# Kernel optimization log

Hardware: AMD Instinct MI355X
Metric: run time of the kernel (lower is better)

Reference implementation:

```python
"""Hybrid bidirectional encoder trunk (parallel gated branches) applied to two request groups with shared weights.

Inputs:  x_prompt (BATCH, SEQ, D_MODEL), x_sample (DEC_BATCH, DEC_SEQ, D_MODEL), per-layer weights stacked on a leading DEPTH axis.
Outputs: (y_prompt (BATCH, SEQ, D_MODEL), y_sample (DEC_BATCH, DEC_SEQ, D_MODEL)).

Per layer: RMSNorm -> one combined input projection whose columns are split among
  (A) bidirectional HGRN2 gated linear recurrence with state expansion (chunkwise form), and
  (B) differential attention with partial rotary (theta 500000, first quarter of each head dim),
  plus the two per-channel sigmoid merge gates; each branch is projected to D_MODEL, merged by its
  sigmoid gate, then one output projection and a residual add; RMSNorm -> squared-ReLU MLP -> residual.
One final RMSNorm after the stack.
"""
import math
import jax, jax.numpy as jnp
from jax import lax
import numpy as np

D_MODEL = 1024
BATCH = 8
SEQ = 2048
DEPTH = 1
DEC_BATCH = 8
DEC_SEQ = 8192

HG_HEADS = 4
HG_HEAD_DIM = 128
HG_WIDTH = HG_HEADS * HG_HEAD_DIM
HG_CHUNK = 64
HG_SCALE = HG_HEAD_DIM ** -0.5
DA_HEADS = 4
DA_HEAD_DIM = 64
DA_V_DIM = 2 * DA_HEAD_DIM
DA_QK_WIDTH = DA_HEADS * 2 * DA_HEAD_DIM
DA_V_WIDTH = DA_HEADS * DA_V_DIM
DA_SCALE = DA_HEAD_DIM ** -0.5
Q_BLOCK = 128
ROT_DIM = DA_HEAD_DIM // 4
ROPE_THETA = 500000.0
D_FF = 4 * D_MODEL
NORM_EPS = 1e-6
SUBLN_EPS = 1e-5
IN_SIZES = (DA_QK_WIDTH, DA_QK_WIDTH, DA_V_WIDTH,
            HG_WIDTH, HG_WIDTH, HG_WIDTH, HG_WIDTH, HG_WIDTH,
            D_MODEL, D_MODEL)
IN_WIDTH = 3 * 512 + 5 * HG_WIDTH + 2 * D_MODEL


F32 = jnp.float32


def _rmsnorm(x, g, eps=NORM_EPS):
    xf = x.astype(F32)
    y = xf * lax.rsqrt(jnp.mean(xf * xf, axis=-1, keepdims=True) + eps) * g.astype(F32)
    return y.astype(x.dtype)


def _gla_chunkwise(q, k, v, log_f):
    """S_t = diag(f_t) S_{t-1} + k_t v_t^T ; o_t = S_t^T q_t, chunkwise. q,k,log_f: (B,H,T,dk); v: (B,H,T,dv)."""
    B, H, T, dk = q.shape
    dv = v.shape[-1]
    n = T // HG_CHUNK

    def chunks(a):
        return a.reshape(B, H, n, HG_CHUNK, a.shape[-1]).transpose(2, 0, 1, 3, 4)

    qc, kc, vc = chunks(q), chunks(k), chunks(v)
    gc = jnp.cumsum(chunks(log_f), axis=3)
    mask = jnp.tril(jnp.ones((HG_CHUNK, HG_CHUNK), dtype=bool))[:, :, None]

    def step(S, inp):
        q_, k_, v_, g_ = inp
        diff = g_[:, :, :, None, :] - g_[:, :, None, :, :]
        decay = jnp.exp(jnp.where(mask, diff, -jnp.inf))
        a = jnp.einsum('bhtk,bhsk,bhtsk->bhts', q_, k_, decay)
        o = (jnp.einsum('bhts,bhsv->bhtv', a, v_)
             + jnp.einsum('bhtk,bhkv->bhtv', q_ * jnp.exp(g_), S))
        g_last = g_[:, :, -1:, :]
        S = (S * jnp.exp(g_last[:, :, 0, :])[..., None]
             + jnp.einsum('bhsk,bhsv->bhkv', k_ * jnp.exp(g_last - g_), v_))
        return S, o

    S0 = jnp.zeros((B, H, dk, dv), F32)
    _, o = lax.scan(step, S0, (qc, kc, vc, gc))
    return o.transpose(1, 2, 0, 3, 4).reshape(B, H, T, dv)


def _partial_rotary(x, pos):
    """Rotary (half-split) on the first ROT_DIM dims of the last axis. x: (B,H,T,d), pos: (T,)."""
    half = ROT_DIM // 2
    inv_freq = ROPE_THETA ** (-jnp.arange(0, ROT_DIM, 2, dtype=F32) / ROT_DIM)
    ang = pos[:, None] * inv_freq[None, :]
    cos, sin = jnp.cos(ang), jnp.sin(ang)
    x1, x2, xp = x[..., :half], x[..., half:ROT_DIM], x[..., ROT_DIM:]
    return jnp.concatenate([x1 * cos - x2 * sin, x2 * cos + x1 * sin, xp], axis=-1)


def _diff_attention(q, k, v, lam):
    """q,k: (B,2H,T,d) with head h components at 2h,2h+1; v: (B,H,T,2d). Bidirectional, 128-query blocks."""
    B, H2, T, d = q.shape
    H = H2 // 2
    nb = T // Q_BLOCK
    qb = q.reshape(B, H2, nb, Q_BLOCK, d).transpose(2, 0, 1, 3, 4)

    def block(qi):
        s = jnp.einsum('bhqd,bhkd->bhqk', qi, k) * DA_SCALE
        p = jax.nn.softmax(s, axis=-1).reshape(B, H, 2, Q_BLOCK, T)
        w = p[:, :, 0] - lam * p[:, :, 1]
        return jnp.einsum('bhqk,bhkv->bhqv', w, v)

    o = lax.map(block, qb)
    return o.transpose(1, 2, 0, 3, 4).reshape(B, H, T, v.shape[-1])


def _layer(x, pos, lidx, norm1, w_in, hg_lb_logits, hg_norm, w_hg_branch,
           lq1, lk1, lq2, lk2, da_subln, w_da_branch, w_out, norm2, w_mlp_in, w_mlp_out):
    B, T, _ = x.shape
    h = _rmsnorm(x, norm1)
    u = h @ w_in
    offs = np.cumsum(np.array(IN_SIZES))[:-1].tolist()
    q_da, k_da, v_da, q_hg, f_fw, f_bw, i_hg, g_hg, gate_hg, gate_da = jnp.split(u, offs, axis=-1)

    lb = jnp.cumsum(jax.nn.softmax(hg_lb_logits.astype(F32), axis=1), axis=1)[:, lidx]
    ff = lb[0] + (1.0 - lb[0]) * jax.nn.sigmoid(f_fw.astype(F32))
    fb = lb[1] + (1.0 - lb[1]) * jax.nn.sigmoid(f_bw.astype(F32))

    def heads(a):
        return a.reshape(B, T, HG_HEADS, HG_HEAD_DIM).transpose(0, 2, 1, 3)

    def rev(a):
        return jnp.flip(a, axis=2)

    q = heads(jax.nn.silu(q_hg.astype(F32)) * HG_SCALE)
    i = heads(i_hg.astype(F32))
    ff, fb = heads(ff), heads(fb)
    o = _gla_chunkwise(jnp.concatenate([q, rev(q)], axis=1),
                       jnp.concatenate([1.0 - ff, rev(1.0 - fb)], axis=1),
                       jnp.concatenate([i, rev(i)], axis=1),
                       jnp.concatenate([jnp.log(ff), rev(jnp.log(fb))], axis=1))
    o = o[:, :HG_HEADS] + rev(o[:, HG_HEADS:])
    o = _rmsnorm(o.transpose(0, 2, 1, 3), hg_norm.reshape(HG_HEADS, HG_HEAD_DIM))
    o = o.reshape(B, T, HG_WIDTH) * jax.nn.silu(g_hg.astype(F32))
    y_hg = o.astype(x.dtype) @ w_hg_branch

    lam_init = 0.8 - 0.6 * math.exp(-0.3 * lidx)
    lam = (jnp.exp(jnp.sum(lq1.astype(F32) * lk1.astype(F32)))
           - jnp.exp(jnp.sum(lq2.astype(F32) * lk2.astype(F32))) + lam_init)
    qa = q_da.astype(F32).reshape(B, T, 2 * DA_HEADS, DA_HEAD_DIM).transpose(0, 2, 1, 3)
    ka = k_da.astype(F32).reshape(B, T, 2 * DA_HEADS, DA_HEAD_DIM).transpose(0, 2, 1, 3)
    va = v_da.astype(F32).reshape(B, T, DA_HEADS, DA_V_DIM).transpose(0, 2, 1, 3)
    oa = _diff_attention(_partial_rotary(qa, pos), _partial_rotary(ka, pos), va, lam)
    oa = _rmsnorm(oa, da_subln, SUBLN_EPS) * (1.0 - lam_init)
    oa = oa.transpose(0, 2, 1, 3).reshape(B, T, DA_V_WIDTH)
    y_da = oa.astype(x.dtype) @ w_da_branch

    m = (jax.nn.sigmoid(gate_hg.astype(F32)) * y_hg.astype(F32)
         + jax.nn.sigmoid(gate_da.astype(F32)) * y_da.astype(F32))
    x = x + m.astype(x.dtype) @ w_out

    h2 = _rmsnorm(x, norm2)
    x = x + jnp.square(jax.nn.relu(h2 @ w_mlp_in)) @ w_mlp_out
    return x


def _trunk(x, norm1, w_in, hg_lb_logits, hg_norm, w_hg_branch, da_lambda_q1, da_lambda_k1,
           da_lambda_q2, da_lambda_k2, da_subln, w_da_branch, w_out, norm2, w_mlp_in,
           w_mlp_out, final_norm):
    pos = jnp.arange(x.shape[1], dtype=F32)
    for l in range(DEPTH):
        x = _layer(x, pos, l, norm1[l], w_in[l], hg_lb_logits, hg_norm[l], w_hg_branch[l],
                   da_lambda_q1[l], da_lambda_k1[l], da_lambda_q2[l], da_lambda_k2[l],
                   da_subln[l], w_da_branch[l], w_out[l], norm2[l], w_mlp_in[l], w_mlp_out[l])
    return _rmsnorm(x, final_norm)


def setup_inputs(seed: int = 0) -> dict:
    key = jax.random.key(seed)
    ks = jax.random.split(key, 18)

    def nrm(k, shape, scale):
        return jax.random.normal(k, shape, F32) * scale

    return {
        'x_prompt': nrm(ks[0], (BATCH, SEQ, D_MODEL), 1.0),
        'x_sample': nrm(ks[1], (DEC_BATCH, DEC_SEQ, D_MODEL), 1.0),
        'norm1': 1.0 + nrm(ks[2], (DEPTH, D_MODEL), 0.02),
        'w_in': nrm(ks[3], (DEPTH, D_MODEL, IN_WIDTH), D_MODEL ** -0.5),
        'hg_lb_logits': nrm(ks[4], (2, DEPTH + 1, HG_WIDTH), 1.0),
        'hg_norm': 1.0 + nrm(ks[5], (DEPTH, HG_WIDTH), 0.02),
        'w_hg_branch': nrm(ks[6], (DEPTH, HG_WIDTH, D_MODEL), HG_WIDTH ** -0.5),
        'da_lambda_q1': nrm(ks[7], (DEPTH, DA_HEAD_DIM), 0.1),
        'da_lambda_k1': nrm(ks[8], (DEPTH, DA_HEAD_DIM), 0.1),
        'da_lambda_q2': nrm(ks[9], (DEPTH, DA_HEAD_DIM), 0.1),
        'da_lambda_k2': nrm(ks[10], (DEPTH, DA_HEAD_DIM), 0.1),
        'da_subln': 1.0 + nrm(ks[11], (DEPTH, DA_V_DIM), 0.02),
        'w_da_branch': nrm(ks[12], (DEPTH, DA_V_WIDTH, D_MODEL), DA_V_WIDTH ** -0.5),
        'w_out': nrm(ks[13], (DEPTH, D_MODEL, D_MODEL), D_MODEL ** -0.5),
        'norm2': 1.0 + nrm(ks[14], (DEPTH, D_MODEL), 0.02),
        'w_mlp_in': nrm(ks[15], (DEPTH, D_MODEL, D_FF), D_MODEL ** -0.5),
        'w_mlp_out': nrm(ks[16], (DEPTH, D_FF, D_MODEL), D_FF ** -0.5),
        'final_norm': 1.0 + nrm(ks[17], (D_MODEL,), 0.02),
    }


def reference(x_prompt, x_sample, norm1, w_in, hg_lb_logits, hg_norm, w_hg_branch,
              da_lambda_q1, da_lambda_k1, da_lambda_q2, da_lambda_k2, da_subln, w_da_branch,
              w_out, norm2, w_mlp_in, w_mlp_out, final_norm):
    y_prompt = _trunk(x_prompt, norm1, w_in, hg_lb_logits, hg_norm, w_hg_branch, da_lambda_q1,
                      da_lambda_k1, da_lambda_q2, da_lambda_k2, da_subln, w_da_branch, w_out,
                      norm2, w_mlp_in, w_mlp_out, final_norm)
    y_sample = _trunk(x_sample, norm1, w_in, hg_lb_logits, hg_norm, w_hg_branch, da_lambda_q1,
                      da_lambda_k1, da_lambda_q2, da_lambda_k2, da_subln, w_da_branch, w_out,
                      norm2, w_mlp_in, w_mlp_out, final_norm)
    return (y_prompt, y_sample)
```

## Files before the change

kernel.hip:

```cpp
#include <hip/hip_runtime.h>
#include <hip/hip_cooperative_groups.h>
#include <cstdio>
#include <cstdint>
namespace cg = cooperative_groups;
namespace pg8 {
#define PG8_LAS __attribute__((address_space(3)))
typedef unsigned short bf16_t;
typedef short bf16x8 __attribute__((ext_vector_type(8)));
typedef float f32x4 __attribute__((ext_vector_type(4)));
typedef unsigned u32x4 __attribute__((ext_vector_type(4)));
constexpr int BM = 256, BK = 64, HALF = 128, HTB = HALF * BK * 2  , STAGE_BYTES = 8 * HTB, NXCD = 8, WGM = 8;

__host__ __device__ __forceinline__ int lds_byte(int r, int c) { const int st = (r >> 4) * 2 + (c >> 5), rr = r & 15, cc = c & 31, ob = rr * 64 + cc * 2; return st * 1024 + (ob ^ (((ob >> 9) & 1) << 5)); }
__host__ __device__ __forceinline__ void stage_rc(int b, int& R, int& C) { const int st = b / 1024, sb = b % 1024, swz = sb ^ (((sb >> 9) & 1) << 5); R = (st >> 1) * 16 + swz / 64; C = (st & 1) * 32 + (swz % 64) / 2; }
__host__ __device__ __forceinline__ int perm32(int rho) { const int n = rho >> 4, i = rho & 15; return 8 * (i >> 2) + 4 * n + (i & 3); }

struct Unit { int pm, pn; };
struct Gemm { const bf16_t* A; const bf16_t* Bt; int M, N, K; };

struct StaticOrder {
    int nM, nN, nwg, G, c;
    __host__ __device__ void init(int M, int N, int G_, int c_) { nM = M / BM; nN = N / BM; nwg = nM * nN; G = G_; c = c_; }
    __host__ __device__ bool next(int i, Unit& u) const {
        const long L = (long)i * G + c; if (L >= nwg) return false;
// ... 97 lines not shown
        }
        if constexpr (ALIGN_EPI) { if (wr == 0) PG8_BAR; }
        if constexpr (!Epi::AFTER_DRAIN) { E(acc, cur, wr, wc, fr, fq); S.done(cur); }
        if (!has_next) break;
#pragma unroll
        for (int a = 0; a < 2; ++a)
#pragma unroll
            for (int b = 0; b < 2; ++b)
#pragma unroll
                for (int m = 0; m < 4; ++m)
#pragma unroll
                    for (int n = 0; n < 2; ++n) acc[a][b][m][n] = (f32x4){0.f, 0.f, 0.f, 0.f};
        cur = nxt; cA = nA; cB = nB; ++ui;
        if constexpr (ALIGN_EPI) { if (wr == 1) PG8_BAR; }
    }
    PG8_WAIT_V(0);
    if constexpr (!ALIGN_EPI) { if (wr == 0) PG8_BAR; }
    PG8_BAR;
    if constexpr (Epi::AFTER_DRAIN) { E.fused(acc, cur, wr, wc, fr, fq, lds, wid, lane); S.done(cur); }
#undef PG8_SA
#undef PG8_SB
#undef PG8_STAGE
#undef PG8_LDA
#undef PG8_LDB
#undef PG8_MMA
#undef PG8_WAIT_V
#undef PG8_WAIT_L
#undef PG8_BAR
#undef PG8_SCHED
}
}

constexpr int DM = 1024, TP = 2048, TS = 8192, MP = 8 * TP, MS = 8 * TS, M = MP + MS;
constexpr int INW = 6144, DFF = 4096;
constexpr size_t MiB = 1u << 20;
constexpr size_t WS_CTL = 0, WS_ROPE = 1 * MiB, WS_PART = 2 * MiB, WS_W = 8 * MiB, WS_XN = 40 * MiB, WS_OHF = 40 * MiB, WS_OHB = 120 * MiB;
constexpr size_t WS_Q = 200 * MiB, WS_K = 280 * MiB, WS_V = 360 * MiB, WS_QH = 440 * MiB, WS_I = 520 * MiB, WS_G = 600 * MiB, WS_F = 680 * MiB;
constexpr size_t WS_MB = 280 * MiB, WS_HID = 200 * MiB, WS_END = 1000 * MiB;
constexpr size_t W_IN = 0, W_HG = (size_t)INW * DM, W_DA = W_HG + 512 * 1024, W_OUT = W_DA + 512 * 1024, W_M1 = W_OUT + 1024 * 1024, W_M2 = W_M1 + (size_t)DFF * DM;
constexpr int LDS_BYTES = 147456;
constexpr float LOG2E = 1.4426950408889634f;
constexpr float C2 = 0.125f * LOG2E;
constexpr float HG_SCALE = 0.08838834764831845f;

#define LAS __attribute__((address_space(3)))
typedef unsigned short bf16_t;
typedef short bf16x8 __attribute__((ext_vector_type(8)));
typedef short s16x4 __attribute__((ext_vector_type(4)));
typedef float f32x4 __attribute__((ext_vector_type(4)));
typedef float f32x16 __attribute__((ext_vector_type(16)));
typedef unsigned u32x4 __attribute__((ext_vector_type(4)));
typedef unsigned u32x2 __attribute__((ext_vector_type(2)));

__device__ __forceinline__ unsigned cvtpk(float lo, float hi) { return pg8::cvt_pk_bf16(lo, hi); }
__device__ __forceinline__ float bf2f(unsigned short b) { return __uint_as_float((unsigned)b << 16); }
__device__ __forceinline__ float bflo(unsigned w) { return __uint_as_float(w << 16); }
__device__ __forceinline__ float bfhi(unsigned w) { return __uint_as_float(w & 0xffff0000u); }
__device__ __forceinline__ float ex2(float x) { return __builtin_amdgcn_exp2f(x); }
__device__ __forceinline__ float sigm(float v) { return __builtin_amdgcn_rcpf(1.f + ex2(-v * LOG2E)); }
__device__ __forceinline__ int crow(int i, int h) { return (i & 3) + 8 * (i >> 2) + 4 * h; }
__device__ __forceinline__ float swap_max(float m) { auto rr = __builtin_amdgcn_permlane32_swap(__float_as_uint(m), __float_as_uint(m), false, false); return fmaxf(__uint_as_float(rr[0]), __uint_as_float(rr[1])); }
__device__ __forceinline__ float swap_sum(float m) { auto rr = __builtin_amdgcn_permlane32_swap(__float_as_uint(m), __float_as_uint(m), false, false); return __uint_as_float(rr[0]) + __uint_as_float(rr[1]); }
#define MFMA32(a, b, c) __builtin_amdgcn_mfma_f32_32x32x16_bf16((a), (b), (c), 0, 0, 0)

namespace epi {
using pg8::Unit; using pg8::f32x4;
__device__ __forceinline__ void st8(bf16_t* p, f32x4 a, f32x4 b) { u32x4 w; w.x = cvtpk(a[0], a[1]); w.y = cvtpk(a[2], a[3]); w.z = cvtpk(b[0], b[1]); w.w = cvtpk(b[2], b[3]); *(u32x4*)p = w; }

struct EpiIn {
    static constexpr bool PERM = true, AFTER_DRAIN = false;
    bf16_t *Q, *K, *V, *QH, *I, *G, *GATES; float* F; const float* lbl; const float* rope;
    __device__ __forceinline__ void operator()(const f32x4 (&acc)[2][2][4][2], const Unit& u, int wr, int wc, int fr, int fq) const {
        const int pn = u.pn, row0 = u.pm * 256 + wr * 64 + fr, cw = wc * 32 + 8 * fq;
        if (pn >= 16) {
            const int col0 = (pn - 16) * 256 + cw;
#pragma unroll
            for (int ai = 0; ai < 2; ++ai)
#pragma unroll
                for (int m = 0; m < 4; ++m) { bf16_t* rp = GATES + (size_t)(row0 + ai * 128 + m * 16) * 2048 + col0;
#pragma unroll
                    for (int bj = 0; bj < 2; ++bj) { f32x4 a = acc[ai][bj][m][0], b = acc[ai][bj][m][1];
#pragma unroll
                        for (int e = 0; e < 4; ++e) { a[e] = sigm(a[e]); b[e] = sigm(b[e]); }
                        st8(rp + bj * 128, a, b); } }
            return;
        }
        const int sec = pn >> 1, col0 = (pn & 1) * 256 + cw;
        if (sec == 4 || sec == 5) {
            const int d = sec - 4;
            f32x4 lb[2][2];
#pragma unroll
            for (int bj = 0; bj < 2; ++bj)
#pragma unroll
                for (int n = 0; n < 2; ++n) { const f32x4 l0 = *(const f32x4*)(lbl + d * 1024 + col0 + bj * 128 + 4 * n), l1 = *(const f32x4*)(lbl + d * 1024 + 512 + col0 + bj * 128 + 4 * n);
#pragma unroll
                    for (int e = 0; e < 4; ++e) lb[bj][n][e] = sigm(l0[e] - l1[e]); }
#pragma unroll
            for (int ai = 0; ai < 2; ++ai)
#pragma unroll
                for (int m = 0; m < 4; ++m) { float* rp = F + (size_t)(row0 + ai * 128 + m * 16) * 1024 + d * 512 + col0;
#pragma unroll
                    for (int bj = 0; bj < 2; ++bj)
#pragma unroll
                        for (int n = 0; n < 2; ++n) { f32x4 a = acc[ai][bj][m][n];
#pragma unroll
                            for (int e = 0; e < 4; ++e) a[e] = lb[bj][n][e] + (1.f - lb[bj][n][e]) * sigm(a[e]);
                            *(f32x4*)(rp + bj * 128 + 4 * n) = a; } }
// ... 72 lines not shown
                if (fq == 0) PART[(size_t)row * 16 + u.pn * 4 + wc] = ss; }
    }
};

struct EpiMlpIn {
    static constexpr bool PERM = true, AFTER_DRAIN = false;
    const float* PART; bf16_t* HID;
    __device__ __forceinline__ void operator()(const f32x4 (&acc)[2][2][4][2], const Unit& u, int wr, int wc, int fr, int fq) const {
        const int row0 = u.pm * 256 + wr * 64 + fr, col0 = u.pn * 256 + wc * 32 + 8 * fq;
#pragma unroll
        for (int ai = 0; ai < 2; ++ai)
#pragma unroll
            for (int m = 0; m < 4; ++m) { const int row = row0 + ai * 128 + m * 16;
                const f32x4* pp = (const f32x4*)(PART + (size_t)row * 16); const f32x4 p0 = pp[0], p1 = pp[1], p2 = pp[2], p3 = pp[3];
                const float s = ((p0[0] + p0[1]) + (p0[2] + p0[3])) + ((p1[0] + p1[1]) + (p1[2] + p1[3])) + ((p2[0] + p2[1]) + (p2[2] + p2[3])) + ((p3[0] + p3[1]) + (p3[2] + p3[3]));
                const float r2 = 1.f / (s * (1.f / 1024.f) + 1e-6f);
#pragma unroll
                for (int bj = 0; bj < 2; ++bj) { f32x4 a = acc[ai][bj][m][0], b = acc[ai][bj][m][1];
#pragma unroll
                    for (int e = 0; e < 4; ++e) { const float x = fmaxf(a[e], 0.f), y = fmaxf(b[e], 0.f); a[e] = x * x * r2; b[e] = y * y * r2; }
                    st8(HID + (size_t)row * DFF + col0 + bj * 128, a, b); } }
    }
};
}

__device__ __forceinline__ float wave_sum(float v) {
#pragma unroll
    for (int o = 1; o < 64; o <<= 1) v += __shfl_xor(v, o);
    return v;
}
__device__ __forceinline__ void transpose_item(const float* W, int K, int N, bf16_t* WT, const float* sc, LAS float* scr, int item, int lane) {
    const int nblk = N / 32, kb = item / nblk, nb = item % nblk, k0 = 64 * kb, n0 = 32 * nb;
#pragma unroll 8
    for (int i = 0; i < 32; ++i) { const int kk = 2 * i + (lane >> 5); float v = W[(size_t)(k0 + kk) * N + n0 + (lane & 31)]; if (sc) v *= sc[k0 + kk]; scr[kk * 33 + (lane & 31)] = v; }
    asm volatile("s_waitcnt lgkmcnt(0)" ::: "memory");
    const int c = lane & 7;
#pragma unroll
    for (int j = 0; j < 4; ++j) { const int n = (lane >> 3) + 8 * j; const LAS float* s = scr + (8 * c) * 33 + n;
        u32x4 o; o.x = cvtpk(s[0 * 33], s[1 * 33]); o.y = cvtpk(s[2 * 33], s[3 * 33]); o.z = cvtpk(s[4 * 33], s[5 * 33]); o.w = cvtpk(s[6 * 33], s[7 * 33]);
        *(u32x4*)(WT + (size_t)(n0 + n) * K + k0 + 8 * c) = o; }
    asm volatile("s_waitcnt lgkmcnt(0)" ::: "memory");
}

struct Args {
    const float* in[18]; float* out; unsigned char* ws; int grid_expect; int pad;
};

namespace att {
constexpr int KROW = 144, VROW = 320, KTILE = 64 * KROW, KBUF = 2 * KTILE, VBUF = 64 * VROW;
constexpr int OFF_K = 0, OFF_V = 2 * KBUF, OFF_X = OFF_V + 2 * VBUF, OFF_MISC = OFF_X + 65536;
static_assert(OFF_MISC + 64 <= LDS_BYTES, "attention LDS map");
typedef short v4i16_t __attribute__((ext_vector_type(4)));
__device__ __forceinline__ s16x4 vtr(const LAS char* p) { return __builtin_bit_cast(s16x4, __builtin_amdgcn_ds_read_tr16_b64_v4i16((LAS v4i16_t*)p)); }

__device__ __forceinline__ void attn_unit(LAS char* lds, int seqbase, int T, int h, int qb, const bf16_t* Qb, const bf16_t* Kb, const bf16_t* Vb, bf16_t* OA, float lam, const float* subln) {
    int tid_ = threadIdx.x; asm volatile("" : "+v"(tid_));
    const int tid = tid_, lane = tid & 63, r = lane & 31, hh = lane >> 5, w = __builtin_amdgcn_readfirstlane(tid >> 6), comp = w >> 2, qs = w & 3;
    const size_t qrow = (size_t)seqbase + qb * 128 + qs * 32 + r;
    bf16x8 qf[4];
#pragma unroll
    for (int d0 = 0; d0 < 4; ++d0) qf[d0] = *(const bf16x8*)(Qb + qrow * 512 + (2 * h + comp) * 64 + d0 * 16 + hh * 8);
    f32x16 o[4];
#pragma unroll
    for (int vt = 0; vt < 4; ++vt)
#pragma unroll
        for (int i = 0; i < 16; ++i) o[vt][i] = 0.f;
    float mrun = -1e30f, lrun = 0.f;
    const int NT = T / 64;
    const bf16_t* ksrc = Kb + ((size_t)seqbase + (tid >> 3)) * 512 + (2 * h) * 64 + (tid & 7) * 8;
    const bf16_t* vsrc = Vb + ((size_t)seqbase + (tid >> 4)) * 512 + h * 128 + (tid & 15) * 8;
    const int kdst = OFF_K + (tid >> 3) * KROW + (tid & 7) * 16, vdst = OFF_V + (tid >> 4) * VROW + (tid & 15) * 16;
    u32x4 kr0, kr1, vr0, vr1;
    kr0 = *(const u32x4*)(ksrc); kr1 = *(const u32x4*)(ksrc + 64); vr0 = *(const u32x4*)(vsrc); vr1 = *(const u32x4*)(vsrc + 32 * 512);
    *(LAS u32x4*)(lds + kdst) = kr0; *(LAS u32x4*)(lds + kdst + KTILE) = kr1; *(LAS u32x4*)(lds + vdst) = vr0; *(LAS u32x4*)(lds + vdst + 32 * VROW) = vr1;
    __syncthreads();
    const int i16 = lane & 15, q4 = i16 >> 2, p4 = i16 & 3, blk = (lane >> 4) & 1;
    const int vlane = (4 * hh + q4) * VROW + (16 * blk + 4 * p4) * 2;
    const int klane = comp * KTILE + r * KROW + hh * 16;
    for (int t = 0; t < NT; ++t) {
        const int buf = t & 1;
        if (t + 1 < NT) { const size_t adv = (size_t)(t + 1) * 64 * 512;
            kr0 = *(const u32x4*)(ksrc + adv); kr1 = *(const u32x4*)(ksrc + adv + 64); vr0 = *(const u32x4*)(vsrc + adv); vr1 = *(const u32x4*)(vsrc + adv + 32 * 512); }
        f32x16 s0, s1;
#pragma unroll
        for (int i = 0; i < 16; ++i) { s0[i] = 0.f; s1[i] = 0.f; }
        const LAS char* kb = lds + OFF_K + buf * KBUF + klane;
#pragma unroll
        for (int d0 = 0; d0 < 4; ++d0) {
            const bf16x8 a0 = *(const LAS bf16x8*)(kb + d0 * 32), a1 = *(const LAS bf16x8*)(kb + 32 * KROW + d0 * 32);
            s0 = MFMA32(a0, qf[d0], s0); s1 = MFMA32(a1, qf[d0], s1);
        }
        float mx = fmaxf(s0[0], s1[0]);
#pragma unroll
        for (int i = 1; i < 16; ++i) mx = fmaxf(mx, fmaxf(s0[i], s1[i]));
        mx = swap_max(mx);
        const float mnew = fmaxf(mrun, mx);
        if (__any(mnew > mrun)) {
            const float alpha = ex2(mrun - mnew);
            lrun *= alpha;
#pragma unroll
            for (int vt = 0; vt < 4; ++vt)
#pragma unroll
                for (int i = 0; i < 16; ++i) o[vt][i] *= alpha;
            mrun = mnew;
        }
        float ls = 0.f;
#pragma unroll
        for (int i = 0; i < 16; ++i) { s0[i] = ex2(s0[i] - mrun); s1[i] = ex2(s1[i] - mrun); ls += s0[i] + s1[i]; }
        lrun += ls;
        bf16x8 pf[4];
#pragma unroll
        for (int s = 0; s < 2; ++s) {
            u32x4 a, b;
            a.x = cvtpk(s0[8 * s + 0], s0[8 * s + 1]); a.y = cvtpk(s0[8 * s + 2], s0[8 * s + 3]); a.z = cvtpk(s0[8 * s + 4], s0[8 * s + 5]); a.w = cvtpk(s0[8 * s + 6], s0[8 * s + 7]);
            b.x = cvtpk(s1[8 * s + 0], s1[8 * s + 1]); b.y = cvtpk(s1[8 * s + 2], s1[8 * s + 3]); b.z = cvtpk(s1[8 * s + 4], s1[8 * s + 5]); b.w = cvtpk(s1[8 * s + 6], s1[8 * s + 7]);
            pf[s] = __builtin_bit_cast(bf16x8, a); pf[2 + s] = __builtin_bit_cast(bf16x8, b);
        }
        const LAS char* vb = lds + OFF_V + buf * VBUF + vlane;
#pragma unroll
        for (int ks = 0; ks < 4; ++ks) {
#pragma unroll
            for (int vt = 0; vt < 4; ++vt) {
                const s16x4 lo = vtr(vb + (16 * ks) * VROW + vt * 64), hi = vtr(vb + (16 * ks + 8) * VROW + vt * 64);
                const bf16x8 vf = __builtin_shufflevector(lo, hi, 0, 1, 2, 3, 4, 5, 6, 7);
                o[vt] = MFMA32(vf, pf[ks], o[vt]);
            }
        }
        if (t + 1 < NT) { const int nb = buf ^ 1;
            *(LAS u32x4*)(lds + kdst + nb * KBUF) = kr0; *(LAS u32x4*)(lds + kdst + nb * KBUF + KTILE) = kr1;
            *(LAS u32x4*)(lds + vdst + nb * VBUF) = vr0; *(LAS u32x4*)(lds + vdst + nb * VBUF + 32 * VROW) = vr1; }
        __syncthreads();
    }
    lrun = swap_sum(lrun);
    const float inv = 1.f / lrun;
    LAS float* X = (LAS float*)(lds + OFF_X) + qs * 4096 + lane;
    if (comp == 1) {
        const float sc = inv * lam;
#pragma unroll
        for (int vt = 0; vt < 4; ++vt)
#pragma unroll
            for (int i = 0; i < 16; ++i) X[(vt * 16 + i) * 64] = o[vt][i] * sc;
    }
    __syncthreads();
    if (comp == 0) {
        float ss = 0.f;
#pragma unroll
        for (int vt = 0; vt < 4; ++vt)
#pragma unroll
            for (int i = 0; i < 16; ++i) { const float d = o[vt][i] * inv - X[(vt * 16 + i) * 64]; o[vt][i] = d; ss += d * d; }
        ss = swap_sum(ss);
        const float rs = 0.8f / sqrtf(ss * (1.f / 128.f) + 1e-5f);
        bf16_t* op = OA + qrow * 512 + h * 128;
#pragma unroll
        for (int vt = 0; vt < 4; ++vt)
#pragma unroll
            for (int g = 0; g < 4; ++g) { const int v = 32 * vt + 8 * g + 4 * hh; const f32x4 sw = *(const f32x4*)(subln + v);
                u32x2 wv; wv.x = cvtpk(o[vt][4 * g] * rs * sw[0], o[vt][4 * g + 1] * rs * sw[1]); wv.y = cvtpk(o[vt][4 * g + 2] * rs * sw[2], o[vt][4 * g + 3] * rs * sw[3]);
                *(u32x2*)(op + v) = wv; }
    }
    __syncthreads();
}
}

namespace gla {
constexpr int QROW = 272, SROW = 144;
constexpr int OFF_QT = 0, OFF_KT = 17408, OFF_KTT = 34816, OFF_VT = 53248, OFF_ST = 62464, OFF_AM = 79872, OFF_TOT = 89088, OFF_GM = 91136, OFF_GL = 91648;
__device__ __forceinline__ void gla_unit(LAS char* lds, int seqbase, int T, int hd, int dir, int vh, const float* F, const bf16_t* QH, const bf16_t* I, bf16_t* OH) {
    int tid_ = threadIdx.x; asm volatile("" : "+v"(tid_));
    const int tid = tid_, lane = tid & 63, r = lane & 31, hh = lane >> 5, w = __builtin_amdgcn_readfirstlane(tid >> 6);
    const int c = tid & 127, seg = tid >> 7, vc = tid & 63, vseg = tid >> 6;
    const int kt = w >> 1, vt = w & 1;
    f32x16 S;
#pragma unroll
    for (int i = 0; i < 16; ++i) S[i] = 0.f;
    LAS float* TOT = (LAS float*)(lds + OFF_TOT); LAS float* GM = (LAS float*)(lds + OFF_GM); LAS float* GL = (LAS float*)(lds + OFF_GL);
    const int NC = T / 64;
    for (int n = 0; n < NC; ++n) {
        float g[16], qv[16], kv[16]; float run = 0.f;
#pragma unroll
        for (int j = 0; j < 16; ++j) { const int t = 64 * n + 16 * seg + j; const size_t row = (size_t)seqbase + (dir ? T - 1 - t : t);
            const float f = F[row * 1024 + dir * 512 + hd * 128 + c]; qv[j] = bf2f(QH[row * 512 + hd * 128 + c]);
            run += __builtin_amdgcn_logf(f); g[j] = run; kv[j] = 1.f - f; }
        unsigned short vv[8];
#pragma unroll
        for (int j = 0; j < 8; ++j) { const int t = 64 * n + 8 * vseg + j; const size_t row = (size_t)seqbase + (dir ? T - 1 - t : t); vv[j] = I[row * 512 + hd * 128 + vh * 64 + vc]; }
// ... 74 lines not shown
        }
        __syncthreads();
    }
}
}

__global__ void __launch_bounds__(512, 2) fwd_megakernel(Args args) {
    extern __shared__ __attribute__((aligned(16))) unsigned char lds_raw[];
    cg::grid_group grid = cg::this_grid();
    LAS unsigned char* lds = (LAS unsigned char*)lds_raw;
    const int tid = threadIdx.x, lane = tid & 63, wave = __builtin_amdgcn_readfirstlane(tid >> 6);
    const int G = gridDim.x, bx = blockIdx.x;
    unsigned char* ws = args.ws;
    const float* x_p = args.in[0]; const float* x_s = args.in[1]; const float* norm1 = args.in[2]; const float* w_in = args.in[3]; const float* lbl = args.in[4];
    const float* hg_norm = args.in[5]; const float* w_hg = args.in[6]; const float* lq1 = args.in[7]; const float* lk1 = args.in[8]; const float* lq2 = args.in[9]; const float* lk2 = args.in[10];
    const float* subln = args.in[11]; const float* w_da = args.in[12]; const float* w_out = args.in[13]; const float* norm2 = args.in[14]; const float* w_m1 = args.in[15]; const float* w_m2 = args.in[16];
    const float* fnorm = args.in[17];
    float* out = args.out;
    unsigned* ctl = (unsigned*)(ws + WS_CTL); float* rope = (float*)(ws + WS_ROPE); float* PART = (float*)(ws + WS_PART);
    bf16_t* Wb = (bf16_t*)(ws + WS_W); bf16_t* XN = (bf16_t*)(ws + WS_XN); bf16_t* OHF = (bf16_t*)(ws + WS_OHF); bf16_t* OHB = (bf16_t*)(ws + WS_OHB);
    bf16_t* Qb = (bf16_t*)(ws + WS_Q); bf16_t* Kb = (bf16_t*)(ws + WS_K); bf16_t* Vb = (bf16_t*)(ws + WS_V); bf16_t* QH = (bf16_t*)(ws + WS_QH); bf16_t* Ib = (bf16_t*)(ws + WS_I);
    bf16_t* Gb = (bf16_t*)(ws + WS_G); float* Fb = (float*)(ws + WS_F); bf16_t* MB = (bf16_t*)(ws + WS_MB); bf16_t* HID = (bf16_t*)(ws + WS_HID);
    bf16_t* GATES = (bf16_t*)out;
    const int gw = bx * 8 + wave, NGW = G * 8;

    {
        LAS float* scr = (LAS float*)(lds + wave * 8448);
        constexpr int I_IN = 16 * 192, I_HG = 8 * 32, I_DA = 8 * 32, I_OUT = 16 * 32, I_M1 = 16 * 128, I_M2 = 64 * 32;
        constexpr int NITEMS = I_IN + I_HG + I_DA + I_OUT + I_M1 + I_M2;
        for (int it = gw; it < NITEMS; it += NGW) {
            int q = it;
            if (q < I_IN) { transpose_item(w_in, 1024, INW, Wb + W_IN, nullptr, scr, q, lane); continue; } q -= I_IN;
            if (q < I_HG) { transpose_item(w_hg, 512, 1024, Wb + W_HG, nullptr, scr, q, lane); continue; } q -= I_HG;
            if (q < I_DA) { transpose_item(w_da, 512, 1024, Wb + W_DA, nullptr, scr, q, lane); continue; } q -= I_DA;
            if (q < I_OUT) { transpose_item(w_out, 1024, 1024, Wb + W_OUT, nullptr, scr, q, lane); continue; } q -= I_OUT;
            if (q < I_M1) { transpose_item(w_m1, 1024, DFF, Wb + W_M1, norm2, scr, q, lane); continue; } q -= I_M1;
            transpose_item(w_m2, DFF, 1024, Wb + W_M2, nullptr, scr, q, lane);
        }
        for (int m = gw; m < M; m += NGW) {
            const float* xr = m < MP ? x_p + (size_t)m * 1024 : x_s + (size_t)(m - MP) * 1024;
            f32x4 v[4]; float s = 0.f;
#pragma unroll
            for (int j = 0; j < 4; ++j) { v[j] = *(const f32x4*)(xr + 4 * lane + 256 * j); s += (v[j][0] * v[j][0] + v[j][1] * v[j][1]) + (v[j][2] * v[j][2] + v[j][3] * v[j][3]); }
            const float rstd = 1.f / sqrtf(wave_sum(s) * (1.f / 1024.f) + 1e-6f);
#pragma unroll
            for (int j = 0; j < 4; ++j) { const f32x4 gn = *(const f32x4*)(norm1 + 4 * lane + 256 * j);
                u32x2 o; o.x = cvtpk(v[j][0] * rstd * gn[0], v[j][1] * rstd * gn[1]); o.y = cvtpk(v[j][2] * rstd * gn[2], v[j][3] * rstd * gn[3]);
                *(u32x2*)(XN + (size_t)m * 1024 + 4 * lane + 256 * j) = o; }
        }
        for (int e = bx * 512 + tid; e < TS * 8; e += G * 512) { const int pos = e >> 3, j = e & 7;
            const float invf = exp2f(-(float)j * (18.931568569324174f / 8.f));
            const float ang = (float)pos * invf; float sn, cs; sincosf(ang, &sn, &cs);
            rope[(size_t)pos * 16 + 2 * j] = cs; rope[(size_t)pos * 16 + 2 * j + 1] = sn; }
        if (bx == 0 && tid < 64) ctl[tid] = 0u;
    }
    grid.sync();

    {
        pg8::Gemm g{XN, Wb + W_IN, M, INW, 1024}; pg8::StaticOrder S; S.init(M, INW, G, bx);
        epi::EpiIn E{Qb, Kb, Vb, QH, Ib, Gb, GATES, Fb, lbl, rope};
        pg8::gemm_phase<epi::EpiIn, pg8::StaticOrder, true, true>(lds, g, S, E);
    }
    grid.sync();

    {
        for (int u = bx; u < 256; u += G) {
            const int grp = u >> 7, uu = u & 127, seq = uu >> 4, hd = (uu >> 2) & 3, dir = (uu >> 1) & 1, vh = uu & 1;
            const int T = grp == 0 ? TS : TP, seqbase = grp == 0 ? MP + seq * TS : seq * TP;
            gla::gla_unit((LAS char*)lds, seqbase, T, hd, dir, vh, Fb, QH, Ib, dir ? OHB : OHF);
        }
        LAS float* misc = (LAS float*)(lds + att::OFF_MISC);
        if (wave == 0) {
            const float a = wave_sum(lq1[lane] * lk1[lane]), b = wave_sum(lq2[lane] * lk2[lane]);
            if (lane == 0) misc[0] = expf(a) - expf(b) + 0.2f;
        }
        __syncthreads();
        const float lam = misc[0];
        constexpr int NU_S = 8 * 4 * (TS / 128), NU_P = 8 * 4 * (TP / 128), NU = NU_S + NU_P;
        for (;;) {
            __syncthreads();
            if (tid == 0) ((LAS unsigned*)misc)[1] = atomicAdd(ctl, 1u);
            __syncthreads();
            const int u = (int)((LAS unsigned*)misc)[1];
            if (u >= NU) break;
            int seqbase, T, h, qb;
            if (u < NU_S) { const int seq = u / (4 * (TS / 128)), rem = u % (4 * (TS / 128)); h = rem / (TS / 128); qb = rem % (TS / 128); T = TS; seqbase = MP + seq * TS; }
            else { const int v = u - NU_S; const int seq = v / (4 * (TP / 128)), rem = v % (4 * (TP / 128)); h = rem / (TP / 128); qb = rem % (TP / 128); T = TP; seqbase = seq * TP; }
            att::attn_unit((LAS char*)lds, seqbase, T, h, qb, Qb, Kb, Vb, Qb  , lam, subln);
        }
    }
    grid.sync();

    for (int m = gw; m < M; m += NGW) {
        const size_t off = (size_t)m * 512 + 8 * lane;
        const u32x4 a = *(const u32x4*)(OHF + off), b = *(const u32x4*)(OHB + off), gg = *(const u32x4*)(Gb + off);
        float v[8] = {bflo(a.x) + bflo(b.x), bfhi(a.x) + bfhi(b.x), bflo(a.y) + bflo(b.y), bfhi(a.y) + bfhi(b.y), bflo(a.z) + bflo(b.z), bfhi(a.z) + bfhi(b.z), bflo(a.w) + bflo(b.w), bfhi(a.w) + bfhi(b.w)};
        float ss = 0.f;
#pragma unroll
        for (int e = 0; e < 8; ++e) ss += v[e] * v[e];
        ss += __shfl_xor(ss, 1); ss += __shfl_xor(ss, 2); ss += __shfl_xor(ss, 4); ss += __shfl_xor(ss, 8);
        const float rs = 1.f / sqrtf(ss * (1.f / 128.f) + 1e-6f);
        const f32x4 n0 = *(const f32x4*)(hg_norm + 8 * lane), n1 = *(const f32x4*)(hg_norm + 8 * lane + 4);
        const float gv[8] = {bflo(gg.x), bfhi(gg.x), bflo(gg.y), bfhi(gg.y), bflo(gg.z), bfhi(gg.z), bflo(gg.w), bfhi(gg.w)};
        u32x4 o; o.x = cvtpk(v[0] * rs * n0[0] * gv[0], v[1] * rs * n0[1] * gv[1]); o.y = cvtpk(v[2] * rs * n0[2] * gv[2], v[3] * rs * n0[3] * gv[3]);
        o.z = cvtpk(v[4] * rs * n1[0] * gv[4], v[5] * rs * n1[1] * gv[5]); o.w = cvtpk(v[6] * rs * n1[2] * gv[6], v[7] * rs * n1[3] * gv[7]);
        *(u32x4*)(OHF + off) = o;
    }
    grid.sync();

    {
        pg8::StaticOrder S; S.init(M, 1024, G, bx);
        { pg8::Gemm g{OHF, Wb + W_HG, M, 1024, 512}; epi::EpiGate<0> E{GATES, MB}; pg8::gemm_phase<epi::EpiGate<0>, pg8::StaticOrder, true, true>(lds, g, S, E); }
        __syncthreads();
        { pg8::Gemm g{Qb, Wb + W_DA, M, 1024, 512}; epi::EpiGate<1> E{GATES, MB}; pg8::gemm_phase<epi::EpiGate<1>, pg8::StaticOrder, true, true>(lds, g, S, E); }
    }
    grid.sync();

    {
        pg8::Gemm g{MB, Wb + W_OUT, M, 1024, 1024}; pg8::StaticOrder S; S.init(M, 1024, G, bx);
        epi::EpiRes<true> E{x_p, x_s, out, XN, PART};
        pg8::gemm_phase<epi::EpiRes<true>, pg8::StaticOrder, true, true>(lds, g, S, E);
    }
    grid.sync();

    {
        pg8::Gemm g{XN, Wb + W_M1, M, DFF, 1024}; pg8::StaticOrder S; S.init(M, DFF, G, bx);
        epi::EpiMlpIn E{PART, HID};
        pg8::gemm_phase<epi::EpiMlpIn, pg8::StaticOrder, true, true>(lds, g, S, E);
    }
    grid.sync();

    {
        pg8::Gemm g{HID, Wb + W_M2, M, 1024, DFF}; pg8::StaticOrder S; S.init(M, 1024, G, bx);
        epi::EpiRes<false> E{nullptr, nullptr, out, nullptr, PART};
        pg8::gemm_phase<epi::EpiRes<false>, pg8::StaticOrder, true, true>(lds, g, S, E);
    }
    grid.sync();

    for (int m = gw; m < M; m += NGW) {
        const f32x4* pp = (const f32x4*)(PART + (size_t)m * 16); const f32x4 p0 = pp[0], p1 = pp[1], p2 = pp[2], p3 = pp[3];
        const float s = ((p0[0] + p0[1]) + (p0[2] + p0[3])) + ((p1[0] + p1[1]) + (p1[2] + p1[3])) + ((p2[0] + p2[1]) + (p2[2] + p2[3])) + ((p3[0] + p3[1]) + (p3[2] + p3[3]));
// ... 29 lines not shown
```

Measured before the change: 6.532 ms.

## Ping-pong attention waves, lazy softmax rescale, and XCD-affine work queues

Reworks the differential-attention inner loop so the two component wave groups alternate between MFMA phases (QK and PV) and vector softmax phases, with explicit barriers, letting matrix and vector work from different waves overlap. The running max is replaced by a reference offset that is only raised when scores exceed a threshold, which skips most rescales of the output accumulators and folds the max subtraction into the QK MFMA initial value. Attention work is split into per-sequence atomic queues, and each block starts on the queue matching its XCD ID, so blocks on one XCD tend to share K/V in cache. It also switches bf16 packing to a compiler conversion and uses v_max3. The risks are reduced numerical headroom from the lazy rescale and more barrier-synchronisation overhead.

```diff
diff --git a/kernel.hip b/kernel.hip
--- a/kernel.hip
+++ b/kernel.hip
@@ -173,7 +173,8 @@
 typedef unsigned u32x4 __attribute__((ext_vector_type(4)));
 typedef unsigned u32x2 __attribute__((ext_vector_type(2)));
 
-__device__ __forceinline__ unsigned cvtpk(float lo, float hi) { return pg8::cvt_pk_bf16(lo, hi); }
+typedef float f32x2_t __attribute__((ext_vector_type(2))); typedef __bf16 bf16x2_t __attribute__((ext_vector_type(2)));
+__device__ __forceinline__ unsigned cvtpk(float lo, float hi) { f32x2_t v = {lo, hi}; bf16x2_t b = __builtin_convertvector(v, bf16x2_t); return __builtin_bit_cast(unsigned, b); }
 __device__ __forceinline__ float bf2f(unsigned short b) { return __uint_as_float((unsigned)b << 16); }
 __device__ __forceinline__ float bflo(unsigned w) { return __uint_as_float(w << 16); }
 __device__ __forceinline__ float bfhi(unsigned w) { return __uint_as_float(w & 0xffff0000u); }
@@ -352,6 +353,9 @@
 static_assert(OFF_MISC + 64 <= LDS_BYTES, "attention LDS map");
 typedef short v4i16_t __attribute__((ext_vector_type(4)));
 __device__ __forceinline__ s16x4 vtr(const LAS char* p) { return __builtin_bit_cast(s16x4, __builtin_amdgcn_ds_read_tr16_b64_v4i16((LAS v4i16_t*)p)); }
+__device__ __forceinline__ float max3f(float a, float b, float c) { float r; asm("v_max3_f32 %0, %1, %2, %3" : "=v"(r) : "v"(a), "v"(b), "v"(c)); return r; }
+#define HBAR() do { asm volatile("s_waitcnt lgkmcnt(0)\n\ts_barrier" ::: "memory"); __builtin_amdgcn_sched_barrier(0); } while (0)
+#define HBAR_S() do { asm volatile("s_waitcnt lgkmcnt(0)\n\ts_barrier\n\ts_nop 15\n\ts_nop 7" : "+v"(s0), "+v"(s1) :: "memory"); __builtin_amdgcn_sched_barrier(0); } while (0)
 
 __device__ __forceinline__ void attn_unit(LAS char* lds, int seqbase, int T, int h, int qb, const bf16_t* Qb, const bf16_t* Kb, const bf16_t* Vb, bf16_t* OA, float lam, const float* subln) {
     int tid_ = threadIdx.x; asm volatile("" : "+v"(tid_));
@@ -365,72 +369,75 @@
     for (int vt = 0; vt < 4; ++vt)
 #pragma unroll
         for (int i = 0; i < 16; ++i) o[vt][i] = 0.f;
-    float mrun = -1e30f, lrun = 0.f;
+    constexpr float THR = 8.f;
+    float mref = 0.f, lrun = 0.f; f32x16 negm;
+#pragma unroll
+    for (int i = 0; i < 16; ++i) negm[i] = 0.f;
     const int NT = T / 64;
     const bf16_t* ksrc = Kb + ((size_t)seqbase + (tid >> 3)) * 512 + (2 * h) * 64 + (tid & 7) * 8;
     const bf16_t* vsrc = Vb + ((size_t)seqbase + (tid >> 4)) * 512 + h * 128 + (tid & 15) * 8;
     const int kdst = OFF_K + (tid >> 3) * KROW + (tid & 7) * 16, vdst = OFF_V + (tid >> 4) * VROW + (tid & 15) * 16;
     u32x4 kr0, kr1, vr0, vr1;
-    kr0 = *(const u32x4*)(ksrc); kr1 = *(const u32x4*)(ksrc + 64); vr0 = *(const u32x4*)(vsrc); vr1 = *(const u32x4*)(vsrc + 32 * 512);
-    *(LAS u32x4*)(lds + kdst) = kr0; *(LAS u32x4*)(lds + kdst + KTILE) = kr1; *(LAS u32x4*)(lds + vdst) = vr0; *(LAS u32x4*)(lds + vdst + 32 * VROW) = vr1;
-    __syncthreads();
     const int i16 = lane & 15, q4 = i16 >> 2, p4 = i16 & 3, blk = (lane >> 4) & 1;
     const int vlane = (4 * hh + q4) * VROW + (16 * blk + 4 * p4) * 2;
     const int klane = comp * KTILE + r * KROW + hh * 16;
-    for (int t = 0; t < NT; ++t) {
-        const int buf = t & 1;
-        if (t + 1 < NT) { const size_t adv = (size_t)(t + 1) * 64 * 512;
-            kr0 = *(const u32x4*)(ksrc + adv); kr1 = *(const u32x4*)(ksrc + adv + 64); vr0 = *(const u32x4*)(vsrc + adv); vr1 = *(const u32x4*)(vsrc + adv + 32 * 512); }
-        f32x16 s0, s1;
-#pragma unroll
-        for (int i = 0; i < 16; ++i) { s0[i] = 0.f; s1[i] = 0.f; }
-        const LAS char* kb = lds + OFF_K + buf * KBUF + klane;
-#pragma unroll
-        for (int d0 = 0; d0 < 4; ++d0) {
-            const bf16x8 a0 = *(const LAS bf16x8*)(kb + d0 * 32), a1 = *(const LAS bf16x8*)(kb + 32 * KROW + d0 * 32);
-            s0 = MFMA32(a0, qf[d0], s0); s1 = MFMA32(a1, qf[d0], s1);
-        }
-        float mx = fmaxf(s0[0], s1[0]);
-#pragma unroll
-        for (int i = 1; i < 16; ++i) mx = fmaxf(mx, fmaxf(s0[i], s1[i]));
-        mx = swap_max(mx);
-        const float mnew = fmaxf(mrun, mx);
-        if (__any(mnew > mrun)) {
-            const float alpha = ex2(mrun - mnew);
-            lrun *= alpha;
-#pragma unroll
-            for (int vt = 0; vt < 4; ++vt)
-#pragma unroll
-                for (int i = 0; i < 16; ++i) o[vt][i] *= alpha;
-            mrun = mnew;
-        }
-        float ls = 0.f;
-#pragma unroll
-        for (int i = 0; i < 16; ++i) { s0[i] = ex2(s0[i] - mrun); s1[i] = ex2(s1[i] - mrun); ls += s0[i] + s1[i]; }
-        lrun += ls;
-        bf16x8 pf[4];
-#pragma unroll
-        for (int s = 0; s < 2; ++s) {
-            u32x4 a, b;
-            a.x = cvtpk(s0[8 * s + 0], s0[8 * s + 1]); a.y = cvtpk(s0[8 * s + 2], s0[8 * s + 3]); a.z = cvtpk(s0[8 * s + 4], s0[8 * s + 5]); a.w = cvtpk(s0[8 * s + 6], s0[8 * s + 7]);
-            b.x = cvtpk(s1[8 * s + 0], s1[8 * s + 1]); b.y = cvtpk(s1[8 * s + 2], s1[8 * s + 3]); b.z = cvtpk(s1[8 * s + 4], s1[8 * s + 5]); b.w = cvtpk(s1[8 * s + 6], s1[8 * s + 7]);
-            pf[s] = __builtin_bit_cast(bf16x8, a); pf[2 + s] = __builtin_bit_cast(bf16x8, b);
-        }
-        const LAS char* vb = lds + OFF_V + buf * VBUF + vlane;
-#pragma unroll
-        for (int ks = 0; ks < 4; ++ks) {
-#pragma unroll
-            for (int vt = 0; vt < 4; ++vt) {
-                const s16x4 lo = vtr(vb + (16 * ks) * VROW + vt * 64), hi = vtr(vb + (16 * ks + 8) * VROW + vt * 64);
-                const bf16x8 vf = __builtin_shufflevector(lo, hi, 0, 1, 2, 3, 4, 5, 6, 7);
-                o[vt] = MFMA32(vf, pf[ks], o[vt]);
-            }
-        }
-        if (t + 1 < NT) { const int nb = buf ^ 1;
-            *(LAS u32x4*)(lds + kdst + nb * KBUF) = kr0; *(LAS u32x4*)(lds + kdst + nb * KBUF + KTILE) = kr1;
-            *(LAS u32x4*)(lds + vdst + nb * VBUF) = vr0; *(LAS u32x4*)(lds + vdst + nb * VBUF + 32 * VROW) = vr1; }
-        __syncthreads();
-    }
+    f32x16 s0, s1; bf16x8 pf[4];
+#define LOADP(t) do { if ((t) + 1 < NT) { const size_t adv_ = (size_t)((t) + 1) * 64 * 512; kr0 = *(const u32x4*)(ksrc + adv_); kr1 = *(const u32x4*)(ksrc + adv_ + 64); } \
+                      if ((t) < NT) { const size_t adv_ = (size_t)(t) * 64 * 512; vr0 = *(const u32x4*)(vsrc + adv_); vr1 = *(const u32x4*)(vsrc + adv_ + 32 * 512); } } while (0)
+#define WRITEP(t) do { if ((t) + 1 < NT) { const int nb_ = ((t) + 1) & 1; *(LAS u32x4*)(lds + kdst + nb_ * KBUF) = kr0; *(LAS u32x4*)(lds + kdst + nb_ * KBUF + KTILE) = kr1; } \
+                       if ((t) < NT) { const int nb_ = (t) & 1; *(LAS u32x4*)(lds + vdst + nb_ * VBUF) = vr0; *(LAS u32x4*)(lds + vdst + nb_ * VBUF + 32 * VROW) = vr1; } } while (0)
+#define MPHASE(t) do { \
+        if ((t) >= 1) { const LAS char* vb_ = lds + OFF_V + (((t) - 1) & 1) * VBUF + vlane; \
+            _Pragma("unroll") for (int ks = 0; ks < 4; ++ks) { \
+                _Pragma("unroll") for (int vt = 0; vt < 4; ++vt) { \
+                    const s16x4 lo_ = vtr(vb_ + (16 * ks) * VROW + vt * 64), hi_ = vtr(vb_ + (16 * ks + 8) * VROW + vt * 64); \
+                    const bf16x8 vf_ = __builtin_shufflevector(lo_, hi_, 0, 1, 2, 3, 4, 5, 6, 7); \
+                    o[vt] = MFMA32(vf_, pf[ks], o[vt]); } } } \
+        if ((t) < NT) { const LAS char* kb_ = lds + OFF_K + ((t) & 1) * KBUF + klane; \
+            _Pragma("unroll") for (int d0 = 0; d0 < 4; ++d0) { \
+                const bf16x8 a0_ = *(const LAS bf16x8*)(kb_ + d0 * 32), a1_ = *(const LAS bf16x8*)(kb_ + 32 * KROW + d0 * 32); \
+                if (d0 == 0) { s0 = MFMA32(a0_, qf[0], negm); s1 = MFMA32(a1_, qf[0], negm); } \
+                else { s0 = MFMA32(a0_, qf[d0], s0); s1 = MFMA32(a1_, qf[d0], s1); } } } } while (0)
+#define VPHASE(FIRST) do { \
+        float mxa_ = max3f(s0[0], s0[1], s1[0]), mxb_ = max3f(s0[2], s0[3], s1[1]); mxa_ = max3f(mxa_, s1[2], s1[3]); \
+        _Pragma("unroll") for (int i = 4; i < 16; i += 4) { mxa_ = max3f(mxa_, s0[i], s0[i + 1]); mxb_ = max3f(mxb_, s0[i + 2], s0[i + 3]); mxa_ = max3f(mxa_, s1[i], s1[i + 1]); mxb_ = max3f(mxb_, s1[i + 2], s1[i + 3]); } \
+        const float mx_ = swap_max(fmaxf(mxa_, mxb_)); \
+        if (__any(mx_ > THR) || (FIRST)) {                         \
+            const float dl_ = (FIRST) ? mx_ : fmaxf(mx_, 0.f); mref += dl_; \
+            _Pragma("unroll") for (int i = 0; i < 16; ++i) { s0[i] -= dl_; s1[i] -= dl_; negm[i] = -mref; } \
+            const float f_ = (FIRST) ? 1.f : ex2(-dl_); lrun *= f_; \
+            _Pragma("unroll") for (int vt = 0; vt < 4; ++vt) _Pragma("unroll") for (int i = 0; i < 16; ++i) o[vt][i] *= f_; } \
+        float ls_ = 0.f; \
+        _Pragma("unroll") for (int i = 0; i < 16; ++i) { s0[i] = ex2(s0[i]); s1[i] = ex2(s1[i]); ls_ += s0[i] + s1[i]; } \
+        lrun += ls_; \
+        _Pragma("unroll") for (int s = 0; s < 2; ++s) { u32x4 a_, b_; \
+            a_.x = cvtpk(s0[8 * s + 0], s0[8 * s + 1]); a_.y = cvtpk(s0[8 * s + 2], s0[8 * s + 3]); a_.z = cvtpk(s0[8 * s + 4], s0[8 * s + 5]); a_.w = cvtpk(s0[8 * s + 6], s0[8 * s + 7]); \
+            b_.x = cvtpk(s1[8 * s + 0], s1[8 * s + 1]); b_.y = cvtpk(s1[8 * s + 2], s1[8 * s + 3]); b_.z = cvtpk(s1[8 * s + 4], s1[8 * s + 5]); b_.w = cvtpk(s1[8 * s + 6], s1[8 * s + 7]); \
+            pf[s] = __builtin_bit_cast(bf16x8, a_); pf[2 + s] = __builtin_bit_cast(bf16x8, b_); } } while (0)
+
+    kr0 = *(const u32x4*)(ksrc); kr1 = *(const u32x4*)(ksrc + 64);
+    *(LAS u32x4*)(lds + kdst) = kr0; *(LAS u32x4*)(lds + kdst + KTILE) = kr1;
+    LOADP(0);
+    HBAR();
+    if (comp == 0) {
+        MPHASE(0); HBAR_S();
+        for (int t = 0; t < NT; ++t) {
+            VPHASE(t == 0); WRITEP(t); LOADP(t + 1); HBAR();
+            MPHASE(t + 1); HBAR_S();
+        }
+        HBAR();
+    } else {
+        WRITEP(0); LOADP(1); HBAR();
+        for (int t = 0; t < NT; ++t) {
+            MPHASE(t); HBAR_S();
+            VPHASE(t == 0); WRITEP(t + 1); LOADP(t + 2); HBAR();
+        }
+        MPHASE(NT); HBAR();
+    }
+#undef LOADP
+#undef WRITEP
+#undef MPHASE
+#undef VPHASE
     lrun = swap_sum(lrun);
     const float inv = 1.f / lrun;
     LAS float* X = (LAS float*)(lds + OFF_X) + qs * 4096 + lane;
@@ -611,7 +618,7 @@
             const float invf = exp2f(-(float)j * (18.931568569324174f / 8.f));
             const float ang = (float)pos * invf; float sn, cs; sincosf(ang, &sn, &cs);
             rope[(size_t)pos * 16 + 2 * j] = cs; rope[(size_t)pos * 16 + 2 * j + 1] = sn; }
-        if (bx == 0 && tid < 64) ctl[tid] = 0u;
+        if (bx == 0) ctl[tid] = 0u;
     }
     grid.sync();
 
@@ -635,17 +642,21 @@
         }
         __syncthreads();
         const float lam = misc[0];
-        constexpr int NU_S = 8 * 4 * (TS / 128), NU_P = 8 * 4 * (TP / 128), NU = NU_S + NU_P;
-        for (;;) {
-            __syncthreads();
-            if (tid == 0) ((LAS unsigned*)misc)[1] = atomicAdd(ctl, 1u);
-            __syncthreads();
-            const int u = (int)((LAS unsigned*)misc)[1];
-            if (u >= NU) break;
-            int seqbase, T, h, qb;
-            if (u < NU_S) { const int seq = u / (4 * (TS / 128)), rem = u % (4 * (TS / 128)); h = rem / (TS / 128); qb = rem % (TS / 128); T = TS; seqbase = MP + seq * TS; }
-            else { const int v = u - NU_S; const int seq = v / (4 * (TP / 128)), rem = v % (4 * (TP / 128)); h = rem / (TP / 128); qb = rem % (TP / 128); T = TP; seqbase = seq * TP; }
-            att::attn_unit((LAS char*)lds, seqbase, T, h, qb, Qb, Kb, Vb, Qb  , lam, subln);
+        constexpr int NQ_S = 4 * (TS / 128), NQ = NQ_S + 4 * (TP / 128);
+        const int xcc = (int)((unsigned)__builtin_amdgcn_s_getreg((3 << 11) | 20) & 7u);
+        for (int k = 0; k < 8; ++k) {
+            const int x = (xcc + k) & 7;
+            for (;;) {
+                __syncthreads();
+                if (tid == 0) ((LAS unsigned*)misc)[1] = atomicAdd(ctl + 64 * x, 1u);
+                __syncthreads();
+                const int i = (int)((LAS unsigned*)misc)[1];
+                if (i >= NQ) break;
+                int seqbase, T, h, qb;
+                if (i < NQ_S) { h = i >> 6; qb = i & 63; T = TS; seqbase = MP + x * TS; }
+                else { const int j = i - NQ_S; h = j >> 4; qb = j & 15; T = TP; seqbase = x * TP; }
+                att::attn_unit((LAS char*)lds, seqbase, T, h, qb, Qb, Kb, Vb, Qb  , lam, subln);
+            }
         }
     }
     grid.sync();
```

Result: faster. 5.925 ms (median of 2 runs) (-9.3%).
